# Performance work log

Hardware: AMD Instinct MI355X
Metric: run time of the kernel (lower is better)

The kernel has to match this reference:

```python
"""One layer of a hybrid diffusion / flow-matching backbone, run for two request groups with shared weights.

Trunk layer (pre-RMSNorm, adaLN modulation, plain residual adds):
  h = RMSNorm(x) * (1 + scale1) + shift1
  x = x + gate1 * W_o( sigmoid(za) * GQA_attn(h) + sigmoid(zr) * HGRN2_bidir(h) )
  h = RMSNorm(x) * (1 + scale2) + shift2
  x = x + gate2 * ConvFFN(h)
with one combined input projection feeding both token mixers and both merge gates.
Context tokens are modulated by c_ctx and read only context; latent tokens are modulated by c,
attend in one softmax to all latent keys (2-D axial rotary) plus all cached context keys, and
start each HGRN2 direction scan from that direction's final context state.

Inputs:
  x_prompt   (BATCH, SEQ, D_MODEL)            context tokens of new requests
  x_sample   (DEC_BATCH, DEC_SEQ, D_MODEL)    noisy latent tokens (grid width GRID_W)
  c          (DEC_BATCH, D_MODEL)             conditioning vector of the denoising requests
  cache_k    (DEC_BATCH, DEPTH, PAST_LEN, N_KV_HEADS, HEAD_DIM)  normalised context keys
  cache_v    (DEC_BATCH, DEPTH, PAST_LEN, N_KV_HEADS, HEAD_DIM)  context values
  state_hgrn (DEC_BATCH, DEPTH, 2, R_HEADS, R_DK, R_DV)          final context HGRN2 state [fwd, bwd]
  c_ctx (D_MODEL,) and the layer weights.
Outputs (tuple):
  y_prompt       (BATCH, SEQ, D_MODEL)
  y_sample       (DEC_BATCH, DEC_SEQ, D_MODEL)
  new_cache_k    (BATCH, DEPTH, SEQ, N_KV_HEADS, HEAD_DIM)
  new_cache_v    (BATCH, DEPTH, SEQ, N_KV_HEADS, HEAD_DIM)
  new_state_hgrn (BATCH, DEPTH, 2, R_HEADS, R_DK, R_DV)
"""
import jax, jax.numpy as jnp
from jax import lax
import numpy as np

D_MODEL = 1024
BATCH = 16
SEQ = 256
DEPTH = 1
DEC_BATCH = 8
DEC_SEQ = 2048
PAST_LEN = 512

GRID_W = 64
HEAD_DIM = 64
N_HEADS = D_MODEL // HEAD_DIM
N_KV_HEADS = N_HEADS // 4
KV_GROUP = N_HEADS // N_KV_HEADS
ROPE_THETA = 10000.0
Q_BLOCK = 128
R_DK = 128
R_HEADS = D_MODEL // R_DK
R_DV = D_MODEL // R_HEADS
CHUNK = 64
D_FF = 2816
EPS = 1e-6
ATT_W = N_HEADS * HEAD_DIM
KV_W = N_KV_HEADS * HEAD_DIM
REC_K = R_HEADS * R_DK
REC_V = R_HEADS * R_DV
IN_WIDTHS = (ATT_W, KV_W, KV_W, REC_K, REC_K, REC_K, REC_V, REC_V, D_MODEL, D_MODEL)
IN_W = sum(IN_WIDTHS)
IN_SPLITS = tuple(int(s) for s in np.cumsum(IN_WIDTHS)[:-1])


def rmsnorm(x, gain):
    xf = x.astype(jnp.float32)
    y = xf * lax.rsqrt(jnp.mean(xf * xf, axis=-1, keepdims=True) + EPS)
    return (y * gain.astype(jnp.float32)).astype(x.dtype)


def axial_angles(n_tokens):
    rows = n_tokens // GRID_W
    row = jnp.repeat(jnp.arange(rows, dtype=jnp.float32), GRID_W)
    col = jnp.tile(jnp.arange(GRID_W, dtype=jnp.float32), rows)
    half = HEAD_DIM // 2
    inv_freq = 1.0 / (ROPE_THETA ** (jnp.arange(0, half, 2, dtype=jnp.float32) / half))
    return row[:, None] * inv_freq, col[:, None] * inv_freq


def _rotate(xa, ang):
    x1, x2 = jnp.split(xa, 2, axis=-1)
    cos = jnp.cos(ang)[None, :, None, :]
    sin = jnp.sin(ang)[None, :, None, :]
    return jnp.concatenate([x1 * cos - x2 * sin, x1 * sin + x2 * cos], axis=-1)


def apply_axial_rope(x, ang_row, ang_col):
    xf = x.astype(jnp.float32)
    half = HEAD_DIM // 2
    return jnp.concatenate([_rotate(xf[..., :half], ang_row), _rotate(xf[..., half:], ang_col)], axis=-1).astype(x.dtype)


def block_attention(q, k, v):
    B, Lq = q.shape[0], q.shape[1]
    nb = Lq // Q_BLOCK
    qb = q.reshape(B, nb, Q_BLOCK, N_KV_HEADS, KV_GROUP, HEAD_DIM).transpose(1, 0, 2, 3, 4, 5)
    kf = k.astype(jnp.float32)
    vf = v.astype(jnp.float32)
    scale = HEAD_DIM ** -0.5

    def one_block(qblk):
        s = jnp.einsum("bqkgd,bskd->bkgqs", qblk.astype(jnp.float32), kf) * scale
        p = jax.nn.softmax(s, axis=-1)
        return jnp.einsum("bkgqs,bskd->bqkgd", p, vf)

    o = lax.map(one_block, qb)
    return o.transpose(1, 0, 2, 3, 4, 5).reshape(B, Lq, ATT_W).astype(q.dtype)


def chunk_recurrence(q, k, v, g, s0):
    B, L, H, _ = q.shape
    DV = v.shape[-1]
    nc = L // CHUNK

    def to_chunks(a):
        return a.reshape(B, nc, CHUNK, H, a.shape[-1]).transpose(1, 0, 3, 2, 4)

    causal = jnp.tril(jnp.ones((CHUNK, CHUNK), jnp.float32))

    def step(S, inp):
        qc, kc, vc, gc = inp
        b = jnp.cumsum(gc, axis=2)
        b_last = b[:, :, -1:, :]
        q_dec = qc * jnp.exp(b)
        k_dec = kc * jnp.exp(-b)
        scores = jnp.einsum("bhtk,bhsk->bhts", q_dec, k_dec) * causal
        o = jnp.einsum("bhts,bhsv->bhtv", scores, vc) + jnp.einsum("bhtk,bhkv->bhtv", q_dec, S)
        S_new = jnp.exp(b_last[:, :, 0, :])[..., None] * S + jnp.einsum("bhsk,bhsv->bhkv", kc * jnp.exp(b_last - b), vc)
        return S_new, o

    S_fin, o = lax.scan(step, s0.astype(jnp.float32), (to_chunks(q), to_chunks(k), to_chunks(v), to_chunks(g)))
    return o.transpose(1, 0, 3, 2, 4).reshape(B, L, H, DV), S_fin


def token_mixer(h, w_in, w_o, q_gain, k_gain, r_gain, lb, ang_row, ang_col, ctx_k, ctx_v, s0_fwd, s0_bwd):
    B, L, _ = h.shape
    f32 = jnp.float32
    aq, ak, av, rq, rf_fwd, rf_bwd, ri, rg, za, zr = jnp.split(h @ w_in, IN_SPLITS, axis=-1)
    q = rmsnorm(aq.reshape(B, L, N_HEADS, HEAD_DIM), q_gain)
    k = rmsnorm(ak.reshape(B, L, N_KV_HEADS, HEAD_DIM), k_gain)
    v = av.reshape(B, L, N_KV_HEADS, HEAD_DIM)
    if ctx_k is None:
        k_all, v_all = k, v
    else:
        q = apply_axial_rope(q, ang_row, ang_col)
        k = apply_axial_rope(k, ang_row, ang_col)
        k_all = jnp.concatenate([k, ctx_k.astype(k.dtype)], axis=1)
        v_all = jnp.concatenate([v, ctx_v.astype(v.dtype)], axis=1)
    attn = block_attention(q, k_all, v_all)
    rqf = jax.nn.silu(rq.astype(f32)).reshape(B, L, R_HEADS, R_DK) * (R_DK ** -0.5)
    rif = ri.astype(f32).reshape(B, L, R_HEADS, R_DV)

    def gates(zf, lb_d):
        f = lb_d + (1.0 - lb_d) * jax.nn.sigmoid(zf.astype(f32).reshape(B, L, R_HEADS, R_DK))
        return 1.0 - f, jnp.log(f)

    k_f, g_f = gates(rf_fwd, lb[0])
    k_b, g_b = gates(rf_bwd, lb[1])
    if s0_fwd is None:
        s0_fwd = jnp.zeros((B, R_HEADS, R_DK, R_DV), f32)
        s0_bwd = jnp.zeros((B, R_HEADS, R_DK, R_DV), f32)
    o_f, S_f = chunk_recurrence(rqf, k_f, rif, g_f, s0_fwd)
    o_b, S_b = chunk_recurrence(rqf[:, ::-1], k_b[:, ::-1], rif[:, ::-1], g_b[:, ::-1], s0_bwd)
    o_rec = rmsnorm(o_f + o_b[:, ::-1], r_gain) * jax.nn.silu(rg.astype(f32)).reshape(B, L, R_HEADS, R_DV)
    rec = o_rec.reshape(B, L, REC_V).astype(h.dtype)
    merged = jax.nn.sigmoid(za) * attn + jax.nn.sigmoid(zr) * rec
    return merged @ w_o, k, v, S_f, S_b


def conv_ffn(h, w_up, conv_w, conv_b, w_down):
    u = h @ w_up
    up = jnp.pad(u, ((0, 0), (1, 1), (0, 0)))
    u = up[:, :-2] * conv_w[0] + up[:, 1:-1] * conv_w[1] + up[:, 2:] * conv_w[2] + conv_b
    a, b = jnp.split(u, 2, axis=-1)
    return (jax.nn.silu(a) * b) @ w_down


def adaln(cond, w, b):
    mod = (jax.nn.silu(cond) @ w + b).reshape(cond.shape[0], 6, D_MODEL)
    return tuple(mod[:, i][:, None, :] for i in range(6))


def setup_inputs(seed: int = 0) -> dict:
    key = jax.random.key(seed)
    ks = jax.random.split(key, 24)
    d = D_MODEL

    def nrm(k, shape, s):
        return jax.random.normal(k, shape, jnp.float32) * s

    return {
        "x_prompt": nrm(ks[0], (BATCH, SEQ, d), 1.0),
        "x_sample": nrm(ks[1], (DEC_BATCH, DEC_SEQ, d), 1.0),
        "c": nrm(ks[2], (DEC_BATCH, d), 1.0),
        "cache_k": nrm(ks[3], (DEC_BATCH, DEPTH, PAST_LEN, N_KV_HEADS, HEAD_DIM), 1.0),
        "cache_v": nrm(ks[4], (DEC_BATCH, DEPTH, PAST_LEN, N_KV_HEADS, HEAD_DIM), 1.0),
        "state_hgrn": nrm(ks[5], (DEC_BATCH, DEPTH, 2, R_HEADS, R_DK, R_DV), 0.5),
        "c_ctx": nrm(ks[6], (d,), 1.0),
        "ada_w": nrm(ks[7], (DEPTH, d, 6 * d), 0.5 * d ** -0.5),
        "ada_b": nrm(ks[8], (DEPTH, 6 * d), 0.02),
        "norm1": 1.0 + nrm(ks[9], (DEPTH, d), 0.02),
        "norm2": 1.0 + nrm(ks[10], (DEPTH, d), 0.02),
        "w_in": nrm(ks[11], (DEPTH, d, IN_W), d ** -0.5),
        "q_norm": 1.0 + nrm(ks[12], (DEPTH, HEAD_DIM), 0.02),
        "k_norm": 1.0 + nrm(ks[13], (DEPTH, HEAD_DIM), 0.02),
        "hgrn_lb_logits": nrm(ks[14], (2, DEPTH + 1, REC_K), 0.1),
        "hgrn_norm": 1.0 + nrm(ks[15], (DEPTH, R_DV), 0.02),
        "w_o": nrm(ks[16], (DEPTH, d, d), d ** -0.5),
        "w_up": nrm(ks[17], (DEPTH, d, 2 * D_FF), d ** -0.5),
        "conv_w": nrm(ks[18], (DEPTH, 3, 2 * D_FF), 3 ** -0.5),
        "conv_b": nrm(ks[19], (DEPTH, 2 * D_FF), 0.02),
        "w_down": nrm(ks[20], (DEPTH, D_FF, d), D_FF ** -0.5),
        "final_norm": 1.0 + nrm(ks[21], (d,), 0.02),
    }


def reference(x_prompt, x_sample, c, cache_k, cache_v, state_hgrn, c_ctx, ada_w, ada_b, norm1, norm2,
              w_in, q_norm, k_norm, hgrn_lb_logits, hgrn_norm, w_o, w_up, conv_w, conv_b, w_down, final_norm):
    lb_all = jnp.cumsum(jax.nn.softmax(hgrn_lb_logits.astype(jnp.float32), axis=1), axis=1)
    ang_row, ang_col = axial_angles(x_sample.shape[1])
    xp, xs = x_prompt, x_sample
    new_k, new_v, new_s = [], [], []
    for l in range(DEPTH):
        lb = lb_all[:, l].reshape(2, R_HEADS, R_DK)
        sh1, sc1, g1, sh2, sc2, g2 = adaln(c_ctx[None, :], ada_w[l], ada_b[l])
        h = rmsnorm(xp, norm1[l]) * (1.0 + sc1) + sh1
        out, k_c, v_c, s_f, s_b = token_mixer(h, w_in[l], w_o[l], q_norm[l], k_norm[l], hgrn_norm[l], lb,
                                              None, None, None, None, None, None)
        xp = xp + g1 * out
        h = rmsnorm(xp, norm2[l]) * (1.0 + sc2) + sh2
        xp = xp + g2 * conv_ffn(h, w_up[l], conv_w[l], conv_b[l], w_down[l])
        new_k.append(k_c)
        new_v.append(v_c)
        new_s.append(jnp.stack([s_f, s_b], axis=1).astype(xp.dtype))
        sh1, sc1, g1, sh2, sc2, g2 = adaln(c, ada_w[l], ada_b[l])
        h = rmsnorm(xs, norm1[l]) * (1.0 + sc1) + sh1
        out, _, _, _, _ = token_mixer(h, w_in[l], w_o[l], q_norm[l], k_norm[l], hgrn_norm[l], lb,
                                      ang_row, ang_col, cache_k[:, l], cache_v[:, l],
                                      state_hgrn[:, l, 0], state_hgrn[:, l, 1])
        xs = xs + g1 * out
        h = rmsnorm(xs, norm2[l]) * (1.0 + sc2) + sh2
        xs = xs + g2 * conv_ffn(h, w_up[l], conv_w[l], conv_b[l], w_down[l])
    y_prompt = rmsnorm(xp, final_norm)
    y_sample = rmsnorm(xs, final_norm)
    new_cache_k = jnp.stack(new_k, axis=1)
    new_cache_v = jnp.stack(new_v, axis=1)
    new_state_hgrn = jnp.stack(new_s, axis=1)
    return (y_prompt, y_sample, new_cache_k, new_cache_v, new_state_hgrn)
```

## Files before the change

### kernel.hip

```cpp
#include <hip/hip_runtime.h>
#include <hip/hip_cooperative_groups.h>
#include <hip/hip_bf16.h>
#include <cstdio>
#include <cstdint>
#include <cmath>
namespace cg = cooperative_groups;

constexpr int DM = 1024, NPR = 4096  , MTOT = 20480, MH = 10240  ;
constexpr int INW = 8704, DFF = 2816, UPW = 5632;
constexpr int KVP = 256;
constexpr float EPS = 1e-6f;
constexpr float QSCALE = 0.125f * 1.4426950408889634f;

#define GAS __attribute__((address_space(1)))
#define LAS __attribute__((address_space(3)))
typedef unsigned short bf16_t;
typedef float f32x2 __attribute__((ext_vector_type(2)));
typedef unsigned u32x2 __attribute__((ext_vector_type(2)));
typedef float f32x16 __attribute__((ext_vector_type(16)));

__device__ __forceinline__ float bf2f(unsigned short h) { return __uint_as_float(((unsigned)h) << 16); }
__device__ __forceinline__ float bflo(unsigned w) { return __uint_as_float(w << 16); }
__device__ __forceinline__ float bfhi(unsigned w) { return __uint_as_float(w & 0xffff0000u); }
__device__ __forceinline__ float fsigmoid(float x) { return __builtin_amdgcn_rcpf(1.0f + __expf(-x)); }
// ... 542 lines not shown
  STEP(pB0,pB1,pA0,pA1,NT-1,false,false,false); RESC();
  { float sacc=pB0[0]+pB0[1]; _Pragma("unroll") for(int r=2;r<16;++r)sacc+=pB0[r]; _Pragma("unroll") for(int r=0;r<16;++r)sacc+=pB1[r]; l_reg+=sacc;
    pw0=(u32x4){PKW(pB0,0),PKW(pB0,2),PKW(pB0,4),PKW(pB0,6)};pw1=(u32x4){PKW(pB0,8),PKW(pB0,10),PKW(pB0,12),PKW(pB0,14)};pw2=(u32x4){PKW(pB1,0),PKW(pB1,2),PKW(pB1,4),PKW(pB1,6)};pw3=(u32x4){PKW(pB1,8),PKW(pB1,10),PKW(pB1,12),PKW(pB1,14)};
    SBAR(); pv(o,vb0+sl_cur,PAF(0),PAF(1),PAF(2),PAF(3)); }
  #undef PKW
  #undef PAF
  #undef VFR
  #undef PIN
  #undef MX3
  #undef GAPA
  #undef GAPB
  #undef EX
  #undef VRD
  #undef KRD
  #undef STEP
  #undef ENDW
  {auto rr=__builtin_amdgcn_permlane32_swap(__float_as_uint(l_reg),__float_as_uint(l_reg),false,false);l_reg=__uint_as_float(rr[0])+__uint_as_float(rr[1]);}
  if(hi==0)wsf[32+r32]=l_reg;asm volatile("s_waitcnt lgkmcnt(0)":::"memory");
  float rli[16];
  #pragma unroll
  for(int r=0;r<16;++r)rli[r]=__builtin_amdgcn_rcpf(wsf[32+crow(r,hi)]);
  bf16*Ow=Ou+(long)(wid*QBLK)*DM;
  { bf16*stg=(bf16*)(shm+LDS_OST)+wid*2048;
    #pragma unroll
    for(int r=0;r<16;++r){const int orow=crow(r,hi);
      #pragma unroll
      for(int d0=0;d0<2;++d0)stg[orow*64+d0*32+r32]=__float2bfloat16(o[d0][r]*rli[r]);}
    asm volatile("s_waitcnt lgkmcnt(0)":::"memory");
    #pragma unroll
    for(int i=0;i<4;++i){const int row=i*8+(lane>>3),ch=lane&7; const u32x4 v=*(const u32x4*)(stg+row*64+ch*8); if(wr_)ATTN_STORE16(Ow+(long)row*DM+ch*8,v);} }
  asm volatile("s_waitcnt lgkmcnt(0)\n\ts_barrier":::"memory");
  #undef DMA_K
  #undef DMA_V
  #undef CMASK
  #undef START
  #undef RESC
  #undef ROT
}
constexpr int ATTN_LDS_BYTES=LDS_BYTES;
#undef SBAR
#undef WAIT_BAR
}

#ifndef MK_SINGLE
#define MK_SINGLE 1
#endif
constexpr int NWAVES = 8, NTHR = 512;
constexpr size_t MiB = 1u << 20;
constexpr size_t WS_CTL = 0, WS_BAR = 8192, WS_MOD = 32768, WS_ROWSS = 262144, CTL_ZERO_BYTES = 262144 + 20480 * 4, WS_SHW = 1024 * 1024, WS_GAM = 1280 * 1024, WS_ROPE = 512 * 1024, WS_LBT = 528 * 1024, WS_MODB = 768 * 1024;
constexpr size_t WS_WIN = 2 * MiB, WS_WO = 19 * MiB, WS_WUP = 21 * MiB, WS_WDN = 32 * MiB;
constexpr size_t WS_H = 38 * MiB, WS_Q = 58 * MiB, WS_ZA = 78 * MiB, WS_RQ = 98 * MiB, WS_GF = 118 * MiB, WS_GB = 138 * MiB, WS_RI = 158 * MiB, WS_PP = 178 * MiB, WS_K = 243 * MiB, WS_V = 243 * MiB + 6400 * 1024;
constexpr size_t WS_U = 58 * MiB, WS_ACT = 168 * MiB, WS_H2 = 223 * MiB, WS_END = 256 * MiB;
constexpr int RING_BYTES = 131072, LDS_BYTES = 147456;
constexpr int N_PHASES = 21;

typedef unsigned v4u __attribute__((ext_vector_type(4)));
#define LDS_WAIT() asm volatile("s_waitcnt lgkmcnt(0)" ::: "memory")
__device__ __forceinline__ unsigned f2bf(float f) { unsigned u = __builtin_bit_cast(unsigned, f); return (u + 0x7fffu + ((u >> 16) & 1u)) >> 16; }
__device__ __forceinline__ unsigned pk2(float lo, float hi) { return pg8::cvt_pk_bf16(lo, hi); }

#define RLX_AGENT __ATOMIC_RELAXED, __HIP_MEMORY_SCOPE_AGENT
#define XB_TMO      128
#define XB_XCNT(j)  (256  + 64 * (j))
#define XB_XSUB(j)  (1280 + 64 * (j))
#define XB_XGEN(j)  (2304 + 64 * (j))
#define XB_TOP      3328
#define XB_TOPGEN   3392
#define XCD_BAR_WORDS 3456
#define XB_SPIN_CAP (1u << 18)

__device__ __forceinline__ unsigned xb_ld(unsigned* p)              { return __hip_atomic_load(p, __ATOMIC_RELAXED, __HIP_MEMORY_SCOPE_AGENT); }
__device__ __forceinline__ unsigned xb_add(unsigned* p, unsigned v) { return __hip_atomic_fetch_add(p, v, __ATOMIC_RELAXED, __HIP_MEMORY_SCOPE_AGENT); }
__device__ __forceinline__ unsigned xb_xcc_id() { return (unsigned)__builtin_amdgcn_s_getreg((3 << 11) | 20) & 0xFu; }
#define XB_SPIN(cond, bar) do { unsigned _sp = 0; while (cond) { __builtin_amdgcn_s_sleep(1); \
    if ((++_sp & 255u) == 0u) { if (xb_ld(&(bar)[XB_TMO])) break; if (_sp > XB_SPIN_CAP) { atomicAdd(&(bar)[XB_TMO], 1u); break; } } } } while (0)

struct XcdBarrier {
    unsigned* bar; unsigned x;
    volatile LAS unsigned* st;
};

__device__ __forceinline__ XcdBarrier xcd_barrier_post(unsigned* bar, volatile LAS unsigned* st) {
    XcdBarrier b; b.bar = bar; b.x = xb_xcc_id(); b.st = st;
    if (threadIdx.x == 0) (void)xb_add(&bar[XB_XCNT(b.x)], 1u);
    return b;
}
__device__ __forceinline__ void xcd_barrier_complete(unsigned* bar, unsigned x, unsigned& nloc, unsigned& nx) {
    const unsigned G = gridDim.x * gridDim.y * gridDim.z;
    unsigned sum, cnt, mine, sp = 0u;
    for (;;) {
        sum = 0u; cnt = 0u; mine = 0u;
#pragma unroll
        for (unsigned j = 0; j < 16; ++j) { const unsigned c = xb_ld(&bar[XB_XCNT(j)]); sum += c; cnt += (c > 0u) ? 1u : 0u; mine = (j == x) ? c : mine; }
        if (sum == G) break;
        __builtin_amdgcn_s_sleep(1);
        if ((++sp & 255u) == 0u) { if (xb_ld(&bar[XB_TMO])) break; if (sp > XB_SPIN_CAP) { atomicAdd(&bar[XB_TMO], 1u); break; } }
    }
    nloc = mine > 0u ? mine : 1u; nx = cnt > 0u ? cnt : 1u;
}

__device__ __forceinline__ void xcd_barrier(const XcdBarrier& b) {
    asm volatile("s_waitcnt vmcnt(0)" ::: "memory");
    __syncthreads();
    if (threadIdx.x == 0) {
        unsigned* bar = b.bar;
        __builtin_amdgcn_s_waitcnt(0);
        unsigned nloc = b.st[0], nx = b.st[1];
// ... 173 lines not shown
            f32x16 o;
#pragma unroll
            for (int r = 0; r < 16; ++r) o[r] = 0.f;
#pragma unroll
            for (int ks = 0; ks < 4; ++ks) {
                const pg8::bf16x8 af = *(const LAS pg8::bf16x8*)(lds + R_SC + (to * 32 + r32) * 144 + (16 * ks + 8 * hi) * 2);
                const pg8::bf16x8 bf = *(const LAS pg8::bf16x8*)(lds + R_VT + (dvo * 32 + r32) * 144 + (16 * ks + 8 * hi) * 2);
                o = __builtin_amdgcn_mfma_f32_32x32x16_bf16(af, bf, o, 0, 0, 0);
            }
#pragma unroll
            for (int ks = 0; ks < 8; ++ks) {
                const pg8::bf16x8 af = *(const LAS pg8::bf16x8*)(lds + R_QD + (to * 32 + r32) * 272 + (16 * ks + 8 * hi) * 2);
                const pg8::bf16x8 bf = *(const LAS pg8::bf16x8*)(lds + R_ST + (dvo * 32 + r32) * 272 + (16 * ks + 8 * hi) * 2);
                o = __builtin_amdgcn_mfma_f32_32x32x16_bf16(af, bf, o, 0, 0, 0);
            }
            if (wr_)
#pragma unroll
            for (int r = 0; r < 16; ++r) { const int t = to * 32 + crow(r, hi); G[(size_t)REC_ROW(c, t) * DM + colb + dvo * 32 + r32] = (bf16_t)f2bf(o[r]); }
            float dec[16];
#pragma unroll
            for (int r = 0; r < 16; ++r) dec[r] = *(const LAS float*)(lds + R_DEC + (kb * 32 + crow(r, hi)) * 4);
#pragma unroll
            for (int x = 0; x < 2; ++x)
#pragma unroll
                for (int r = 0; r < 16; ++r) S[x][r] *= dec[r];
#pragma unroll
            for (int ks = 0; ks < 4; ++ks) {
                const pg8::bf16x8 af = *(const LAS pg8::bf16x8*)(lds + R_K2T + (kb * 32 + r32) * 144 + (16 * ks + 8 * hi) * 2);
#pragma unroll
                for (int x = 0; x < 2; ++x) {
                    const pg8::bf16x8 bf = *(const LAS pg8::bf16x8*)(lds + R_VT + ((dvt0 + x) * 32 + r32) * 144 + (16 * ks + 8 * hi) * 2);
                    S[x] = __builtin_amdgcn_mfma_f32_32x32x16_bf16(af, bf, S[x], 0, 0, 0);
                }
            }
        }
        __syncthreads();
        REC_WRITE_ST();
    }
    if (sfin && wr_) {
#pragma unroll
        for (int x = 0; x < 2; ++x)
#pragma unroll
            for (int r = 0; r < 16; ++r) sfin[(size_t)(kb * 32 + crow(r, hi)) * 128 + (dvt0 + x) * 32 + r32] = S[x][r];
    }
#undef REC_WRITE_ST
#undef REC_ROW
#undef REC_LOAD
}

typedef const __attribute__((address_space(4))) Args* KArgs;
#define WSB(off) ((bf16_t*)(ws + (off)))
#define WSF(off) ((float*)(ws + (off)))
__device__ __forceinline__ bf16_t* h1_buf(unsigned char* ws, float* dout, int hfx) { return hfx ? (bf16_t*)(dout + (size_t)MH * DM) : WSB(WS_H); }
__device__ __forceinline__ void do_norm1(KArgs ap, int hfx, int gwb, int ngwb, int lane) {
    unsigned char* const ws = ap->ws; const float* xp = ap->in[0]; const float* xs = ap->in[1]; const float* adab = ap->in[8]; const float* mod = WSF(WS_MOD);
    bf16_t* Hd = h1_buf(ws, ap->out, hfx); bf16_t* Kb = WSB(WS_K); bf16_t* Vb = WSB(WS_V);
    for (int r = gwb; r < MH; r += ngwb) { const int grow = hfx * MH + r; const float* src = grow < NPR ? xp + (size_t)grow * DM : xs + (size_t)(grow - NPR) * DM;
        norm_row<0>(src, ap->in[9], mod + mod_of_row(grow) * 6144, adab, 0, 1024, Hd + (size_t)r * DM, nullptr, lane); }
    const int nb = hfx ? 5 : 3, b0 = hfx ? 3 : 0;
    for (int r = gwb; r < 2 * nb * 512; r += ngwb) { const int kv = r / (nb * 512), rr = r % (nb * 512), b = rr >> 9, p = rr & 511;
        const float* src = (kv ? ap->in[4] : ap->in[3]) + ((size_t)(b0 + b) * 512 + p) * KVP + 4 * lane;
        bf16_t* dst = (kv ? Vb : Kb) + (size_t)((hfx ? b * 2560 : NPR + b * 2560) + 2048 + p) * KVP + 4 * lane;
        const pg8::f32x4 v = *(const pg8::f32x4*)src; u32x2 wv; wv.x = pk2(v[0], v[1]); wv.y = pk2(v[2], v[3]); *(u32x2*)dst = wv; }
}
__device__ __forceinline__ void do_final(KArgs ap, int hfx, int gwb, int ngwb, int lane) {
    float* dout = ap->out;
    for (int r = gwb; r < MH; r += ngwb) { float* row = dout + (size_t)(hfx * MH + r) * DM; norm_row<1>(row, ap->in[21], nullptr, nullptr, 0, 0, nullptr, row, lane); }
}

__global__ void __launch_bounds__(NTHR, 2) fwd_mega(Args args) {
    extern __shared__ __attribute__((aligned(16))) unsigned char lds_raw[];
    LAS unsigned char* lds = (LAS unsigned char*)lds_raw;
    const int G = gridDim.x, bx = blockIdx.x, NGW = G * NWAVES;
#define PH_IDS() int tid = threadIdx.x; asm volatile("" : "+v"(tid)); const int lane = tid & 63, wave = __builtin_amdgcn_readfirstlane(tid >> 6), gw = bx * NWAVES + wave; (void)lane; (void)gw; \
    KArgs ap = (KArgs)__builtin_amdgcn_kernarg_segment_ptr(); asm volatile("" : "+s"(ap)); unsigned char* const ws = ap->ws; float* const dout = ap->out; (void)ws; (void)dout;
#define AIN(i) (ap->in[i])
    const int lo = args.ph_lo, hi_ph = args.ph_hi;
    volatile LAS unsigned* bst = (volatile LAS unsigned*)(lds + RING_BYTES + 64);
    if (threadIdx.x < 2) bst[threadIdx.x] = 0u;
    __syncthreads();
    XcdBarrier xbar = xcd_barrier_post((unsigned*)(args.ws + WS_BAR), bst);
    cg::grid_group grid = cg::this_grid();
#ifndef PHMASK
#define PHMASK 0xFFFF
#endif
#define PEN(j) (((PHMASK) >> (j)) & 1)
#ifndef DUPMASK
#define DUPMASK 0
#endif
#define DUP(j) (((DUPMASK) >> (j)) & 1)
#define IN(k) (lo <= (k) && (k) < hi_ph)
#define SEAM(k) do { if (IN(k) && IN((k) + 1)) { if (lo < 0) grid.sync();     xcd_barrier(xbar); } } while (0)

    if (PEN(10) && IN(0)) { PH_IDS(); p0_prep(ap, lds, gw, NGW, wave, lane); if (DUP(10)) p0_prep(ap, lds, gw, NGW, wave, lane, true); SEAM(0); }

    for (int hf = 0; hf < 2; ++hf) {
        const int pb = 1 + hf * 10;
        if (PEN(0) && IN(pb + 0) && hf == 0) { PH_IDS(); for (int rep_ = 0; rep_ <= DUP(0); ++rep_) {
            const float* adab = AIN(8); const float* mod = WSF(WS_MOD);
            do_norm1(ap, 0, gw, NGW, lane);
            if (hf == 0) { float* modb = WSF(WS_MODB); for (int i = gw * 64 + lane; i < 9 * 6144; i += NGW * 64) modb[i] = mod[i] + adab[i % 6144];
                float* gam = WSF(WS_GAM); const float* n2 = AIN(10); for (int i = gw * 64 + lane; i < 9 * 1024; i += NGW * 64) { const int b = i >> 10, cc = i & 1023; gam[i] = n2[cc] * (1.0f + mod[b * 6144 + 4096 + cc] + adab[4096 + cc]); }
                float* shw = WSF(WS_SHW); const bf16_t* WUP = WSB(WS_WUP);
                for (int p = gw; p < UPW; p += NGW) {
                    const v4u w0 = *(const v4u*)(WUP + (size_t)p * DM + 16 * lane), w1 = *(const v4u*)(WUP + (size_t)p * DM + 16 * lane + 8);
                    float wv[16];
#pragma unroll
                    for (int q = 0; q < 4; ++q) { wv[2 * q] = bflo(w0[q]); wv[2 * q + 1] = bfhi(w0[q]); wv[8 + 2 * q] = bflo(w1[q]); wv[8 + 2 * q + 1] = bfhi(w1[q]); }
                    const int T = p >> 8, pl = p & 255, lc = T * 256 + ((pl >> 5) & 3) * 64 + (pl >> 7) * 32 + (pl & 31);
#pragma unroll 1
                    for (int b = 0; b < 9; ++b) { float s = 0.f;
#pragma unroll
                        for (int q = 0; q < 4; ++q) { const pg8::f32x4 a = *(const pg8::f32x4*)(mod + b * 6144 + 3072 + 16 * lane + 4 * q) + *(const pg8::f32x4*)(adab + 3072 + 16 * lane + 4 * q);
                            s += a[0] * wv[4 * q] + a[1] * wv[4 * q + 1] + a[2] * wv[4 * q + 2] + a[3] * wv[4 * q + 3]; }
                        s = wave_sum(s); if (lane == 0) shw[b * UPW + lc] = s; }
                }
            }
            }
            SEAM(pb + 0);
        }
        if (PEN(1) && IN(pb + 1)) { PH_IDS(); for (int rep_ = 0; rep_ <= DUP(1); ++rep_) {
            pg8::Gemm g{h1_buf(ws, dout, hf), WSB(WS_WIN), MH, INW, DM}; pg8::StaticOrder S; S.init(MH, INW, G, bx);
            float* nck = dout + (size_t)MTOT * DM; float* ncv = nck + (size_t)NPR * KVP;
            pg8::EpiInProj E{WSB(WS_Q), WSB(WS_K), WSB(WS_V), WSB(WS_RQ), WSB(WS_GF), WSB(WS_GB), WSB(WS_RI), WSB(WS_ZA), WSB(WS_PP), nck, ncv, AIN(12), AIN(13), WSF(WS_LBT), WSF(WS_ROPE), hf};
            pg8::gemm_phase<pg8::EpiInProj, pg8::StaticOrder, true, true>(lds, g, S, E);
            if (hf == 1) { const int rem = ((MH / 256) * (INW / 256)) % G;
                if (bx >= rem) do_final(ap, 0, (bx - rem) * NWAVES + wave, (G - rem) * NWAVES, lane); }
            }
            SEAM(pb + 1);
        }
        if (PEN(2) && IN(pb + 2)) { PH_IDS(); for (int rep_ = 0; rep_ <= DUP(2); ++rep_) {
            const int nlong = hf ? 80 : 48, nbig = hf ? 640 : 384, nshort = hf ? 0 : 256, nsmall = hf ? 0 : 256;
#ifndef DUPREC
#define DUPREC 0
#endif
#ifndef DUPATT
#define DUPATT 0
#endif
            const int ndl = DUPREC ? nlong : 0, nda = DUPATT ? nbig : 0;
            const int ntot = ndl + nda + nlong + nbig + nshort + nsmall;
            LAS int* slot = (LAS int*)(lds + RING_BYTES); unsigned* ctl = (unsigned*)(ws + WS_CTL);
            bf16_t* Qb = WSB(WS_Q); bf16_t* Kb = WSB(WS_K); bf16_t* Vb = WSB(WS_V); bf16_t* RQ = WSB(WS_RQ); bf16_t* GF = WSB(WS_GF); bf16_t* GB = WSB(WS_GB); bf16_t* RI = WSB(WS_RI);
            float* nst = dout + (size_t)MTOT * DM + 2 * (size_t)NPR * KVP;
            for (;;) {
                __syncthreads();
                if (tid == 0) *slot = (int)atomicAdd(ctl + 64 * hf + ((DUP(2) && rep_ == 0) ? 16 : 0), 1u);
                __syncthreads();
                int it = *slot;
                if (it >= ntot) break;
                bool wr = !(DUP(2) && rep_ == 0);
                if (it < ndl) wr = false; else { it -= ndl; if (it < nda) { wr = false; it += nlong; } else it -= nda; }
                if (it < nlong) {
                    const int b = it >> 4, rh = (it >> 1) & 7, dir = it & 1; const int bglob = hf ? 3 + b : b;
                    rec_scan(lds, RQ, dir ? GB : GF, RI, (hf ? 0 : NPR) + b * 2048, 2048, rh, dir, AIN(5) + (size_t)((bglob * 2 + dir) * 8 + rh) * 16384, nullptr, wr);
                } else if ((it -= nlong) < nbig) {
                    const int gq = it & 3, qb = (it >> 2) & 7, kvh = (it >> 5) & 3, b = it >> 7, h = kvh * 4 + gq;
                    const int lrow0 = (hf ? 0 : NPR) + b * 2048 + qb * 256, kvr0 = (hf ? 0 : NPR) + b * 2560;
                    attn_body::attn_unit<8>((const attn_body::bf16*)(Qb + (size_t)lrow0 * DM + h * 64), (const attn_body::bf16*)(Kb + (size_t)kvr0 * KVP + kvh * 64), (const attn_body::bf16*)(Vb + (size_t)kvr0 * KVP + kvh * 64),
                                            (attn_body::bf16*)(Qb + (size_t)lrow0 * DM + h * 64), 40, (char*)lds_raw, wr);
                } else if ((it -= nbig) < nshort) {
                    const int seq = it >> 4, rh = (it >> 1) & 7, dir = it & 1;
                    rec_scan(lds, RQ, dir ? GB : GF, RI, seq * 256, 256, rh, dir, nullptr, nst + (size_t)((seq * 2 + dir) * 8 + rh) * 16384, wr);
                } else {
                    it -= nshort; const int seq = it >> 4, h = it & 15, kvh = h >> 2;
                    attn_body::attn_unit<8>((const attn_body::bf16*)(Qb + (size_t)(seq * 256) * DM + h * 64), (const attn_body::bf16*)(Kb + (size_t)(seq * 256) * KVP + kvh * 64), (const attn_body::bf16*)(Vb + (size_t)(seq * 256) * KVP + kvh * 64),
                                            (attn_body::bf16*)(Qb + (size_t)(seq * 256) * DM + h * 64), 4, (char*)lds_raw, wr);
                }
            }
            if (DUP(2) && rep_ == 0) xcd_barrier(xbar);
            }
            SEAM(pb + 2);
        }
        if (PEN(3) && IN(pb + 3)) { PH_IDS(); for (int rep_ = 0; rep_ <= DUP(3); ++rep_) {
            const float* hg = AIN(15); bf16_t* Qb = WSB(WS_Q); bf16_t* ZA = WSB(WS_ZA); bf16_t* GF = WSB(WS_GF); bf16_t* GB = WSB(WS_GB); bf16_t* PP = WSB(WS_PP); bf16_t* H = WSB(WS_H);
            for (int r = gw; r < MH; r += NGW) {
                const size_t off = (size_t)r * DM + 16 * lane;
                v4u o[2], z[2], f[2], bq[2], p[2];
#pragma unroll
                for (int e = 0; e < 2; ++e) { o[e] = *(const v4u*)(Qb + off + 8 * e); z[e] = *(const v4u*)(ZA + off + 8 * e); f[e] = *(const v4u*)(GF + off + 8 * e); bq[e] = *(const v4u*)(GB + off + 8 * e); p[e] = *(const v4u*)(PP + off + 8 * e); }
                float s[16]; float ss = 0.f;
#pragma unroll
                for (int e = 0; e < 2; ++e)
#pragma unroll
                    for (int q = 0; q < 4; ++q) { s[8 * e + 2 * q] = bflo(f[e][q]) + bflo(bq[e][q]); s[8 * e + 2 * q + 1] = bfhi(f[e][q]) + bfhi(bq[e][q]); }
#pragma unroll
                for (int q = 0; q < 16; ++q) ss += s[q] * s[q];
                ss += __shfl_xor(ss, 1); ss += __shfl_xor(ss, 2); ss += __shfl_xor(ss, 4);
                const float rs = __builtin_amdgcn_rsqf(ss * (1.0f / 128.0f) + EPS);
                const int gc = (16 * lane) & 127;
                v4u outw[2];
#pragma unroll
                for (int e = 0; e < 2; ++e)
#pragma unroll
                    for (int q = 0; q < 4; ++q) {
                        const int i0 = 8 * e + 2 * q;
                        const float m0 = bflo(o[e][q]) * bflo(z[e][q]) + bflo(p[e][q]) * (s[i0] * rs * hg[gc + i0]);
                        const float m1 = bfhi(o[e][q]) * bfhi(z[e][q]) + bfhi(p[e][q]) * (s[i0 + 1] * rs * hg[gc + i0 + 1]);
                        outw[e][q] = pk2(m0, m1);
                    }
                *(v4u*)(H + off) = outw[0]; *(v4u*)(H + off + 8) = outw[1];
            }
            }
            SEAM(pb + 3);
        }
        if (PEN(4) && IN(pb + 4)) { PH_IDS(); for (int rep_ = 0; rep_ <= DUP(4); ++rep_) {
            pg8::Gemm g{WSB(WS_H), WSB(WS_WO), MH, DM, DM}; pg8::StaticOrder S; S.init(MH, DM, G, bx);
            pg8::EpiResidW E{AIN(0), AIN(1), dout, WSF(WS_MODB), WSF(WS_GAM), WSB(WS_H2), WSF(WS_ROWSS), 2048, hf};
            pg8::gemm_phase<pg8::EpiResidW, pg8::StaticOrder, true, true>(lds, g, S, E);
            }
            SEAM(pb + 4);
        }
        if (PEN(6) && IN(pb + 6)) { PH_IDS(); for (int rep_ = 0; rep_ <= DUP(6); ++rep_) {
            pg8::Gemm g{WSB(WS_H2), WSB(WS_WUP), MH, UPW, DM}; pg8::StaticOrder S; S.init(MH, UPW, G, bx);
            pg8::EpiUp E{WSB(WS_U), UPW, WSF(WS_ROWSS), WSF(WS_SHW), hf};
            pg8::gemm_phase<pg8::EpiUp, pg8::StaticOrder, true, true>(lds, g, S, E);
            }
            SEAM(pb + 6);
        }
        if (PEN(7) && IN(pb + 7)) { PH_IDS(); for (int rep_ = 0; rep_ <= DUP(7); ++rep_) {
            const float* cw = AIN(18); const float* cb = AIN(19); const bf16_t* U = WSB(WS_U); bf16_t* ACT = WSB(WS_ACT);
            for (int item = gw; item < (MH / 16) * 11; item += NGW) {
                const int run = item / 11, st = item - run * 11, r0 = run * 16, grow0 = hf * MH + r0;
                const int t0 = grow0 < NPR ? (grow0 & 255) : ((grow0 - NPR) & 2047); const int Ls = grow0 < NPR ? 256 : 2048;
                const int c = (st * 64 + lane) * 4;
                const pg8::f32x4 wa0 = *(const pg8::f32x4*)(cw + c), wa1 = *(const pg8::f32x4*)(cw + UPW + c), wa2 = *(const pg8::f32x4*)(cw + 2 * UPW + c), ba = *(const pg8::f32x4*)(cb + c);
                const pg8::f32x4 wb0 = *(const pg8::f32x4*)(cw + DFF + c), wb1 = *(const pg8::f32x4*)(cw + UPW + DFF + c), wb2 = *(const pg8::f32x4*)(cw + 2 * UPW + DFF + c), bb = *(const pg8::f32x4*)(cb + DFF + c);
                const bf16_t* up = U + (size_t)r0 * UPW + c;
                u32x2 pa = {0u, 0u}, pb2 = {0u, 0u};
                if (t0 > 0) { pa = *(const u32x2*)(up - UPW); pb2 = *(const u32x2*)(up - UPW + DFF); }
                u32x2 ca = *(const u32x2*)(up), cb2 = *(const u32x2*)(up + DFF);
#pragma unroll
                for (int i = 0; i < 16; ++i) {
                    u32x2 na = {0u, 0u}, nb = {0u, 0u};
                    if (t0 + i < Ls - 1) { na = *(const u32x2*)(up + (size_t)(i + 1) * UPW); nb = *(const u32x2*)(up + (size_t)(i + 1) * UPW + DFF); }
                    pg8::f32x4 a, b;
                    a[0] = wa0[0] * bflo(pa.x) + wa1[0] * bflo(ca.x) + wa2[0] * bflo(na.x) + ba[0]; a[1] = wa0[1] * bfhi(pa.x) + wa1[1] * bfhi(ca.x) + wa2[1] * bfhi(na.x) + ba[1];
                    a[2] = wa0[2] * bflo(pa.y) + wa1[2] * bflo(ca.y) + wa2[2] * bflo(na.y) + ba[2]; a[3] = wa0[3] * bfhi(pa.y) + wa1[3] * bfhi(ca.y) + wa2[3] * bfhi(na.y) + ba[3];
                    b[0] = wb0[0] * bflo(pb2.x) + wb1[0] * bflo(cb2.x) + wb2[0] * bflo(nb.x) + bb[0]; b[1] = wb0[1] * bfhi(pb2.x) + wb1[1] * bfhi(cb2.x) + wb2[1] * bfhi(nb.x) + bb[1];
                    b[2] = wb0[2] * bflo(pb2.y) + wb1[2] * bflo(cb2.y) + wb2[2] * bflo(nb.y) + bb[2]; b[3] = wb0[3] * bfhi(pb2.y) + wb1[3] * bfhi(cb2.y) + wb2[3] * bfhi(nb.y) + bb[3];
                    u32x2 wv; wv.x = pk2(fsilu(a[0]) * b[0], fsilu(a[1]) * b[1]); wv.y = pk2(fsilu(a[2]) * b[2], fsilu(a[3]) * b[3]);
                    *(u32x2*)(ACT + (size_t)(r0 + i) * DFF + c) = wv;
                    pa = ca; pb2 = cb2; ca = na; cb2 = nb;
                }
            }
            }
            SEAM(pb + 7);
        }
        if (PEN(8) && IN(pb + 8)) { PH_IDS(); for (int rep_ = 0; rep_ <= DUP(8); ++rep_) {
            pg8::Gemm g{WSB(WS_ACT), WSB(WS_WDN), MH, DM, DFF}; pg8::StaticOrder S; S.init(MH, DM, G, bx);
            pg8::EpiResid E{dout, dout + (size_t)NPR * DM, dout, WSF(WS_MODB), 5120, hf};
            pg8::gemm_phase<pg8::EpiResid, pg8::StaticOrder, true, true>(lds, g, S, E);
            if (hf == 0) { const int nun = (MH / 256) * (DM / 256); const int first = nun < G ? nun : 0;
                if (bx >= first) do_norm1(ap, 1, (bx - first) * NWAVES + wave, (G - first) * NWAVES, lane); }
            }
            SEAM(pb + 8);
        }
        if (PEN(9) && IN(pb + 9) && hf == 1) { PH_IDS(); do_final(ap, 1, gw, NGW, lane); }
    }
#undef IN
#undef SEAM
}

extern "C" void kernel_launch(void* const* d_in, const int* in_sizes, int n_in, void* d_out, int out_size, void* d_ws, size_t ws_size, hipStream_t stream) {
    static int grid = 0;
    if (grid == 0) {
        if (n_in != 22 || ws_size < WS_END) { fprintf(stderr, "kernel_launch: unexpected n_in %d / ws_size %zu\n", n_in, ws_size); grid = -1; return; }
        int dev = 0, cus = 0, per_cu = 0;
        hipGetDevice(&dev); hipDeviceGetAttribute(&cus, hipDeviceAttributeMultiprocessorCount, dev);
        if (hipFuncSetAttribute((const void*)fwd_mega, hipFuncAttributeMaxDynamicSharedMemorySize, LDS_BYTES) != hipSuccess) { fprintf(stderr, "kernel_launch: hipFuncSetAttribute failed\n"); grid = -1; return; }
        if (hipOccupancyMaxActiveBlocksPerMultiprocessor(&per_cu, (const void*)fwd_mega, NTHR, LDS_BYTES) != hipSuccess || per_cu < 1) { fprintf(stderr, "kernel_launch: occupancy query says %d\n", per_cu); per_cu = 1; }
        (void)hipGetLastError();
        grid = cus;
    }
    if (grid < 0) return;
    hipMemsetAsync((char*)d_ws + WS_CTL, 0, CTL_ZERO_BYTES, stream);
    Args a{};
    for (int i = 0; i < 22; ++i) a.in[i] = (const float*)d_in[i];
    a.out = (float*)d_out; a.ws = (unsigned char*)d_ws;
#if MK_SINGLE
    a.ph_lo = 0; a.ph_hi = N_PHASES;
    void* kargs[] = {&a};
    hipError_t e = hipLaunchCooperativeKernel((const void*)fwd_mega, dim3(grid), dim3(NTHR), kargs, LDS_BYTES, stream);
    if (e != hipSuccess) fprintf(stderr, "kernel_launch: cooperative launch failed: %s (grid %d)\n", hipGetErrorString(e), grid);
#else
    for (int p = 0; p < N_PHASES; ++p) { a.ph_lo = p; a.ph_hi = p + 1; hipLaunchKernelGGL(fwd_mega, dim3(grid), dim3(NTHR), LDS_BYTES, stream, a); }
#endif
}
```

Baseline: 1.620 ms.

## Interleave the two request-group halves in one flattened phase schedule

```diff
diff --git a/kernel.hip b/kernel.hip
--- a/kernel.hip
+++ b/kernel.hip
@@ -618,7 +618,7 @@
 constexpr size_t WS_H = 38 * MiB, WS_Q = 58 * MiB, WS_ZA = 78 * MiB, WS_RQ = 98 * MiB, WS_GF = 118 * MiB, WS_GB = 138 * MiB, WS_RI = 158 * MiB, WS_PP = 178 * MiB, WS_K = 243 * MiB, WS_V = 243 * MiB + 6400 * 1024;
 constexpr size_t WS_U = 58 * MiB, WS_ACT = 168 * MiB, WS_H2 = 223 * MiB, WS_END = 256 * MiB;
 constexpr int RING_BYTES = 131072, LDS_BYTES = 147456;
-constexpr int N_PHASES = 21;
+constexpr int N_PHASES = 15;
 
 typedef unsigned v4u __attribute__((ext_vector_type(4)));
 #define LDS_WAIT() asm volatile("s_waitcnt lgkmcnt(0)" ::: "memory")
@@ -898,13 +898,13 @@
 #define WSB(off) ((bf16_t*)(ws + (off)))
 #define WSF(off) ((float*)(ws + (off)))
 __device__ __forceinline__ bf16_t* h1_buf(unsigned char* ws, float* dout, int hfx) { return hfx ? (bf16_t*)(dout + (size_t)MH * DM) : WSB(WS_H); }
-__device__ __forceinline__ void do_norm1(KArgs ap, int hfx, int gwb, int ngwb, int lane) {
+__device__ __forceinline__ void do_norm1(KArgs ap, int hfx, int gwb, int ngwb, int lane, bool rows, bool cache) {
     unsigned char* const ws = ap->ws; const float* xp = ap->in[0]; const float* xs = ap->in[1]; const float* adab = ap->in[8]; const float* mod = WSF(WS_MOD);
     bf16_t* Hd = h1_buf(ws, ap->out, hfx); bf16_t* Kb = WSB(WS_K); bf16_t* Vb = WSB(WS_V);
-    for (int r = gwb; r < MH; r += ngwb) { const int grow = hfx * MH + r; const float* src = grow < NPR ? xp + (size_t)grow * DM : xs + (size_t)(grow - NPR) * DM;
+    if (rows) for (int r = gwb; r < MH; r += ngwb) { const int grow = hfx * MH + r; const float* src = grow < NPR ? xp + (size_t)grow * DM : xs + (size_t)(grow - NPR) * DM;
         norm_row<0>(src, ap->in[9], mod + mod_of_row(grow) * 6144, adab, 0, 1024, Hd + (size_t)r * DM, nullptr, lane); }
     const int nb = hfx ? 5 : 3, b0 = hfx ? 3 : 0;
-    for (int r = gwb; r < 2 * nb * 512; r += ngwb) { const int kv = r / (nb * 512), rr = r % (nb * 512), b = rr >> 9, p = rr & 511;
+    if (cache) for (int r = gwb; r < 2 * nb * 512; r += ngwb) { const int kv = r / (nb * 512), rr = r % (nb * 512), b = rr >> 9, p = rr & 511;
         const float* src = (kv ? ap->in[4] : ap->in[3]) + ((size_t)(b0 + b) * 512 + p) * KVP + 4 * lane;
         bf16_t* dst = (kv ? Vb : Kb) + (size_t)((hfx ? b * 2560 : NPR + b * 2560) + 2048 + p) * KVP + 4 * lane;
         const pg8::f32x4 v = *(const pg8::f32x4*)src; u32x2 wv; wv.x = pk2(v[0], v[1]); wv.y = pk2(v[2], v[3]); *(u32x2*)dst = wv; }
@@ -938,13 +938,12 @@
 #define IN(k) (lo <= (k) && (k) < hi_ph)
 #define SEAM(k) do { if (IN(k) && IN((k) + 1)) { if (lo < 0) grid.sync();     xcd_barrier(xbar); } } while (0)
 
-    if (PEN(10) && IN(0)) { PH_IDS(); p0_prep(ap, lds, gw, NGW, wave, lane); if (DUP(10)) p0_prep(ap, lds, gw, NGW, wave, lane, true); SEAM(0); }
-
-    for (int hf = 0; hf < 2; ++hf) {
-        const int pb = 1 + hf * 10;
-        if (PEN(0) && IN(pb + 0) && hf == 0) { PH_IDS(); for (int rep_ = 0; rep_ <= DUP(0); ++rep_) {
+    if (IN(0)) { PH_IDS(); p0_prep(ap, lds, gw, NGW, wave, lane); SEAM(0); }
+
+    if (IN(1)) { PH_IDS(); const int hf = 0; const int rep_ = 0; (void)hf; (void)rep_;
+
             const float* adab = AIN(8); const float* mod = WSF(WS_MOD);
-            do_norm1(ap, 0, gw, NGW, lane);
+            do_norm1(ap, 0, gw, NGW, lane, true, true);
             if (hf == 0) { float* modb = WSF(WS_MODB); for (int i = gw * 64 + lane; i < 9 * 6144; i += NGW * 64) modb[i] = mod[i] + adab[i % 6144];
                 float* gam = WSF(WS_GAM); const float* n2 = AIN(10); for (int i = gw * 64 + lane; i < 9 * 1024; i += NGW * 64) { const int b = i >> 10, cc = i & 1023; gam[i] = n2[cc] * (1.0f + mod[b * 6144 + 4096 + cc] + adab[4096 + cc]); }
                 float* shw = WSF(WS_SHW); const bf16_t* WUP = WSB(WS_WUP);
@@ -962,20 +961,20 @@
                         s = wave_sum(s); if (lane == 0) shw[b * UPW + lc] = s; }
                 }
             }
-            }
-            SEAM(pb + 0);
-        }
-        if (PEN(1) && IN(pb + 1)) { PH_IDS(); for (int rep_ = 0; rep_ <= DUP(1); ++rep_) {
+            SEAM(1);
+    }
+    if (IN(2)) { PH_IDS(); const int hf = 0; const int rep_ = 0; (void)hf; (void)rep_;
+
             pg8::Gemm g{h1_buf(ws, dout, hf), WSB(WS_WIN), MH, INW, DM}; pg8::StaticOrder S; S.init(MH, INW, G, bx);
             float* nck = dout + (size_t)MTOT * DM; float* ncv = nck + (size_t)NPR * KVP;
             pg8::EpiInProj E{WSB(WS_Q), WSB(WS_K), WSB(WS_V), WSB(WS_RQ), WSB(WS_GF), WSB(WS_GB), WSB(WS_RI), WSB(WS_ZA), WSB(WS_PP), nck, ncv, AIN(12), AIN(13), WSF(WS_LBT), WSF(WS_ROPE), hf};
             pg8::gemm_phase<pg8::EpiInProj, pg8::StaticOrder, true, true>(lds, g, S, E);
-            if (hf == 1) { const int rem = ((MH / 256) * (INW / 256)) % G;
-                if (bx >= rem) do_final(ap, 0, (bx - rem) * NWAVES + wave, (G - rem) * NWAVES, lane); }
-            }
-            SEAM(pb + 1);
-        }
-        if (PEN(2) && IN(pb + 2)) { PH_IDS(); for (int rep_ = 0; rep_ <= DUP(2); ++rep_) {
+            { const int rem = ((MH / 256) * (INW / 256)) % G;
+              if (bx >= rem) do_norm1(ap, 1, (bx - rem) * NWAVES + wave, (G - rem) * NWAVES, lane, true, false); }
+            SEAM(2);
+    }
+    if (IN(3)) { PH_IDS(); const int hf = 0; const int rep_ = 0; (void)hf; (void)rep_;
+
             const int nlong = hf ? 80 : 48, nbig = hf ? 640 : 384, nshort = hf ? 0 : 256, nsmall = hf ? 0 : 256;
 #ifndef DUPREC
 #define DUPREC 0
@@ -1014,10 +1013,10 @@
                 }
             }
             if (DUP(2) && rep_ == 0) xcd_barrier(xbar);
-            }
-            SEAM(pb + 2);
-        }
-        if (PEN(3) && IN(pb + 3)) { PH_IDS(); for (int rep_ = 0; rep_ <= DUP(3); ++rep_) {
+            SEAM(3);
+    }
+    if (IN(4)) { PH_IDS(); const int hf = 0; const int rep_ = 0; (void)hf; (void)rep_;
+
             const float* hg = AIN(15); bf16_t* Qb = WSB(WS_Q); bf16_t* ZA = WSB(WS_ZA); bf16_t* GF = WSB(WS_GF); bf16_t* GB = WSB(WS_GB); bf16_t* PP = WSB(WS_PP); bf16_t* H = WSB(WS_H);
             for (int r = gw; r < MH; r += NGW) {
                 const size_t off = (size_t)r * DM + 16 * lane;
@@ -1046,24 +1045,106 @@
                     }
                 *(v4u*)(H + off) = outw[0]; *(v4u*)(H + off + 8) = outw[1];
             }
-            }
-            SEAM(pb + 3);
-        }
-        if (PEN(4) && IN(pb + 4)) { PH_IDS(); for (int rep_ = 0; rep_ <= DUP(4); ++rep_) {
-            pg8::Gemm g{WSB(WS_H), WSB(WS_WO), MH, DM, DM}; pg8::StaticOrder S; S.init(MH, DM, G, bx);
-            pg8::EpiResidW E{AIN(0), AIN(1), dout, WSF(WS_MODB), WSF(WS_GAM), WSB(WS_H2), WSF(WS_ROWSS), 2048, hf};
-            pg8::gemm_phase<pg8::EpiResidW, pg8::StaticOrder, true, true>(lds, g, S, E);
-            }
-            SEAM(pb + 4);
-        }
-        if (PEN(6) && IN(pb + 6)) { PH_IDS(); for (int rep_ = 0; rep_ <= DUP(6); ++rep_) {
+            do_norm1(ap, 1, gw, NGW, lane, false, true);
+            SEAM(4);
+    }
+    if (IN(5)) { PH_IDS(); const int hf = 1; const int rep_ = 0; (void)hf; (void)rep_;
+
+            pg8::Gemm g{h1_buf(ws, dout, hf), WSB(WS_WIN), MH, INW, DM}; pg8::StaticOrder S; S.init(MH, INW, G, bx);
+            float* nck = dout + (size_t)MTOT * DM; float* ncv = nck + (size_t)NPR * KVP;
+            pg8::EpiInProj E{WSB(WS_Q), WSB(WS_K), WSB(WS_V), WSB(WS_RQ), WSB(WS_GF), WSB(WS_GB), WSB(WS_RI), WSB(WS_ZA), WSB(WS_PP), nck, ncv, AIN(12), AIN(13), WSF(WS_LBT), WSF(WS_ROPE), hf};
+            pg8::gemm_phase<pg8::EpiInProj, pg8::StaticOrder, true, true>(lds, g, S, E);
+            { const int rem = ((MH / 256) * (INW / 256)) % G;
+              if (bx >= rem) {
+            { pg8::Gemm g{WSB(WS_H), WSB(WS_WO), MH, DM, DM}; pg8::StaticOrder S; S.init(MH, DM, G - rem, bx - rem);
+              pg8::EpiResidW E{AIN(0), AIN(1), dout, WSF(WS_MODB), WSF(WS_GAM), WSB(WS_H2), WSF(WS_ROWSS), 2048, 0};
+              pg8::gemm_phase<pg8::EpiResidW, pg8::StaticOrder, true, true>(lds, g, S, E); }
+              } }
+            SEAM(5);
+    }
+    if (IN(6)) { PH_IDS(); const int hf = 1; const int rep_ = 0; (void)hf; (void)rep_;
+
+            const int nlong = hf ? 80 : 48, nbig = hf ? 640 : 384, nshort = hf ? 0 : 256, nsmall = hf ? 0 : 256;
+#ifndef DUPREC
+#define DUPREC 0
+#endif
+#ifndef DUPATT
+#define DUPATT 0
+#endif
+            const int ndl = DUPREC ? nlong : 0, nda = DUPATT ? nbig : 0;
+            const int ntot = ndl + nda + nlong + nbig + nshort + nsmall;
+            LAS int* slot = (LAS int*)(lds + RING_BYTES); unsigned* ctl = (unsigned*)(ws + WS_CTL);
+            bf16_t* Qb = WSB(WS_Q); bf16_t* Kb = WSB(WS_K); bf16_t* Vb = WSB(WS_V); bf16_t* RQ = WSB(WS_RQ); bf16_t* GF = WSB(WS_GF); bf16_t* GB = WSB(WS_GB); bf16_t* RI = WSB(WS_RI);
+            float* nst = dout + (size_t)MTOT * DM + 2 * (size_t)NPR * KVP;
+            for (;;) {
+                __syncthreads();
+                if (tid == 0) *slot = (int)atomicAdd(ctl + 64 * hf + ((DUP(2) && rep_ == 0) ? 16 : 0), 1u);
+                __syncthreads();
+                int it = *slot;
+                if (it >= ntot) break;
+                bool wr = !(DUP(2) && rep_ == 0);
+                if (it < ndl) wr = false; else { it -= ndl; if (it < nda) { wr = false; it += nlong; } else it -= nda; }
+                if (it < nlong) {
+                    const int b = it >> 4, rh = (it >> 1) & 7, dir = it & 1; const int bglob = hf ? 3 + b : b;
+                    rec_scan(lds, RQ, dir ? GB : GF, RI, (hf ? 0 : NPR) + b * 2048, 2048, rh, dir, AIN(5) + (size_t)((bglob * 2 + dir) * 8 + rh) * 16384, nullptr, wr);
+                } else if ((it -= nlong) < nbig) {
+                    const int gq = it & 3, qb = (it >> 2) & 7, kvh = (it >> 5) & 3, b = it >> 7, h = kvh * 4 + gq;
+                    const int lrow0 = (hf ? 0 : NPR) + b * 2048 + qb * 256, kvr0 = (hf ? 0 : NPR) + b * 2560;
+                    attn_body::attn_unit<8>((const attn_body::bf16*)(Qb + (size_t)lrow0 * DM + h * 64), (const attn_body::bf16*)(Kb + (size_t)kvr0 * KVP + kvh * 64), (const attn_body::bf16*)(Vb + (size_t)kvr0 * KVP + kvh * 64),
+                                            (attn_body::bf16*)(Qb + (size_t)lrow0 * DM + h * 64), 40, (char*)lds_raw, wr);
+                } else if ((it -= nbig) < nshort) {
+                    const int seq = it >> 4, rh = (it >> 1) & 7, dir = it & 1;
+                    rec_scan(lds, RQ, dir ? GB : GF, RI, seq * 256, 256, rh, dir, nullptr, nst + (size_t)((seq * 2 + dir) * 8 + rh) * 16384, wr);
+                } else {
+                    it -= nshort; const int seq = it >> 4, h = it & 15, kvh = h >> 2;
+                    attn_body::attn_unit<8>((const attn_body::bf16*)(Qb + (size_t)(seq * 256) * DM + h * 64), (const attn_body::bf16*)(Kb + (size_t)(seq * 256) * KVP + kvh * 64), (const attn_body::bf16*)(Vb + (size_t)(seq * 256) * KVP + kvh * 64),
+                                            (attn_body::bf16*)(Qb + (size_t)(seq * 256) * DM + h * 64), 4, (char*)lds_raw, wr);
+                }
+            }
+            if (DUP(2) && rep_ == 0) xcd_barrier(xbar);
+            SEAM(6);
+    }
+    if (IN(7)) { PH_IDS(); const int hf = 1; const int rep_ = 0; (void)hf; (void)rep_;
+
+            const float* hg = AIN(15); bf16_t* Qb = WSB(WS_Q); bf16_t* ZA = WSB(WS_ZA); bf16_t* GF = WSB(WS_GF); bf16_t* GB = WSB(WS_GB); bf16_t* PP = WSB(WS_PP); bf16_t* H = WSB(WS_H);
+            for (int r = gw; r < MH; r += NGW) {
+                const size_t off = (size_t)r * DM + 16 * lane;
+                v4u o[2], z[2], f[2], bq[2], p[2];
+#pragma unroll
+                for (int e = 0; e < 2; ++e) { o[e] = *(const v4u*)(Qb + off + 8 * e); z[e] = *(const v4u*)(ZA + off + 8 * e); f[e] = *(const v4u*)(GF + off + 8 * e); bq[e] = *(const v4u*)(GB + off + 8 * e); p[e] = *(const v4u*)(PP + off + 8 * e); }
+                float s[16]; float ss = 0.f;
+#pragma unroll
+                for (int e = 0; e < 2; ++e)
+#pragma unroll
+                    for (int q = 0; q < 4; ++q) { s[8 * e + 2 * q] = bflo(f[e][q]) + bflo(bq[e][q]); s[8 * e + 2 * q + 1] = bfhi(f[e][q]) + bfhi(bq[e][q]); }
+#pragma unroll
+                for (int q = 0; q < 16; ++q) ss += s[q] * s[q];
+                ss += __shfl_xor(ss, 1); ss += __shfl_xor(ss, 2); ss += __shfl_xor(ss, 4);
+                const float rs = __builtin_amdgcn_rsqf(ss * (1.0f / 128.0f) + EPS);
+                const int gc = (16 * lane) & 127;
+                v4u outw[2];
+#pragma unroll
+                for (int e = 0; e < 2; ++e)
+#pragma unroll
+                    for (int q = 0; q < 4; ++q) {
+                        const int i0 = 8 * e + 2 * q;
+                        const float m0 = bflo(o[e][q]) * bflo(z[e][q]) + bflo(p[e][q]) * (s[i0] * rs * hg[gc + i0]);
+                        const float m1 = bfhi(o[e][q]) * bfhi(z[e][q]) + bfhi(p[e][q]) * (s[i0 + 1] * rs * hg[gc + i0 + 1]);
+                        outw[e][q] = pk2(m0, m1);
+                    }
+                *(v4u*)(H + off) = outw[0]; *(v4u*)(H + off + 8) = outw[1];
+            }
+            SEAM(7);
+    }
+    if (IN(8)) { PH_IDS(); const int hf = 0; const int rep_ = 0; (void)hf; (void)rep_;
+
             pg8::Gemm g{WSB(WS_H2), WSB(WS_WUP), MH, UPW, DM}; pg8::StaticOrder S; S.init(MH, UPW, G, bx);
             pg8::EpiUp E{WSB(WS_U), UPW, WSF(WS_ROWSS), WSF(WS_SHW), hf};
             pg8::gemm_phase<pg8::EpiUp, pg8::StaticOrder, true, true>(lds, g, S, E);
-            }
-            SEAM(pb + 6);
-        }
-        if (PEN(7) && IN(pb + 7)) { PH_IDS(); for (int rep_ = 0; rep_ <= DUP(7); ++rep_) {
+            SEAM(8);
+    }
+    if (IN(9)) { PH_IDS(); const int hf = 0; const int rep_ = 0; (void)hf; (void)rep_;
+
             const float* cw = AIN(18); const float* cb = AIN(19); const bf16_t* U = WSB(WS_U); bf16_t* ACT = WSB(WS_ACT);
             for (int item = gw; item < (MH / 16) * 11; item += NGW) {
                 const int run = item / 11, st = item - run * 11, r0 = run * 16, grow0 = hf * MH + r0;
@@ -1089,20 +1170,68 @@
                     pa = ca; pb2 = cb2; ca = na; cb2 = nb;
                 }
             }
-            }
-            SEAM(pb + 7);
-        }
-        if (PEN(8) && IN(pb + 8)) { PH_IDS(); for (int rep_ = 0; rep_ <= DUP(8); ++rep_) {
+            SEAM(9);
+    }
+    if (IN(10)) { PH_IDS(); const int hf = 0; (void)hf;
+            const int nun = (MH / 256) * (DM / 256); const int first = nun < G ? nun : 0;
+            if (first == 0 || bx < first) {
+
             pg8::Gemm g{WSB(WS_ACT), WSB(WS_WDN), MH, DM, DFF}; pg8::StaticOrder S; S.init(MH, DM, G, bx);
             pg8::EpiResid E{dout, dout + (size_t)NPR * DM, dout, WSF(WS_MODB), 5120, hf};
             pg8::gemm_phase<pg8::EpiResid, pg8::StaticOrder, true, true>(lds, g, S, E);
-            if (hf == 0) { const int nun = (MH / 256) * (DM / 256); const int first = nun < G ? nun : 0;
-                if (bx >= first) do_norm1(ap, 1, (bx - first) * NWAVES + wave, (G - first) * NWAVES, lane); }
-            }
-            SEAM(pb + 8);
-        }
-        if (PEN(9) && IN(pb + 9) && hf == 1) { PH_IDS(); do_final(ap, 1, gw, NGW, lane); }
-    }
+            }
+            if (bx >= first) {
+            { pg8::Gemm g{WSB(WS_H), WSB(WS_WO), MH, DM, DM}; pg8::StaticOrder S; S.init(MH, DM, G - first, bx - first);
+              pg8::EpiResidW E{AIN(0), AIN(1), dout, WSF(WS_MODB), WSF(WS_GAM), WSB(WS_H2), WSF(WS_ROWSS), 2048, 1};
+              pg8::gemm_phase<pg8::EpiResidW, pg8::StaticOrder, true, true>(lds, g, S, E); }
+            }
+            SEAM(10);
+    }
+    if (IN(11)) { PH_IDS(); const int hf = 1; const int rep_ = 0; (void)hf; (void)rep_;
+
+            pg8::Gemm g{WSB(WS_H2), WSB(WS_WUP), MH, UPW, DM}; pg8::StaticOrder S; S.init(MH, UPW, G, bx);
+            pg8::EpiUp E{WSB(WS_U), UPW, WSF(WS_ROWSS), WSF(WS_SHW), hf};
+            pg8::gemm_phase<pg8::EpiUp, pg8::StaticOrder, true, true>(lds, g, S, E);
+            { const int rem = ((MH / 256) * (UPW / 256)) % G; if (bx >= rem) do_final(ap, 0, (bx - rem) * NWAVES + wave, (G - rem) * NWAVES, lane); }
+            SEAM(11);
+    }
+    if (IN(12)) { PH_IDS(); const int hf = 1; const int rep_ = 0; (void)hf; (void)rep_;
+
+            const float* cw = AIN(18); const float* cb = AIN(19); const bf16_t* U = WSB(WS_U); bf16_t* ACT = WSB(WS_ACT);
+            for (int item = gw; item < (MH / 16) * 11; item += NGW) {
+                const int run = item / 11, st = item - run * 11, r0 = run * 16, grow0 = hf * MH + r0;
+                const int t0 = grow0 < NPR ? (grow0 & 255) : ((grow0 - NPR) & 2047); const int Ls = grow0 < NPR ? 256 : 2048;
+                const int c = (st * 64 + lane) * 4;
+                const pg8::f32x4 wa0 = *(const pg8::f32x4*)(cw + c), wa1 = *(const pg8::f32x4*)(cw + UPW + c), wa2 = *(const pg8::f32x4*)(cw + 2 * UPW + c), ba = *(const pg8::f32x4*)(cb + c);
+                const pg8::f32x4 wb0 = *(const pg8::f32x4*)(cw + DFF + c), wb1 = *(const pg8::f32x4*)(cw + UPW + DFF + c), wb2 = *(const pg8::f32x4*)(cw + 2 * UPW + DFF + c), bb = *(const pg8::f32x4*)(cb + DFF + c);
+                const bf16_t* up = U + (size_t)r0 * UPW + c;
+                u32x2 pa = {0u, 0u}, pb2 = {0u, 0u};
+                if (t0 > 0) { pa = *(const u32x2*)(up - UPW); pb2 = *(const u32x2*)(up - UPW + DFF); }
+                u32x2 ca = *(const u32x2*)(up), cb2 = *(const u32x2*)(up + DFF);
+#pragma unroll
+                for (int i = 0; i < 16; ++i) {
+                    u32x2 na = {0u, 0u}, nb = {0u, 0u};
+                    if (t0 + i < Ls - 1) { na = *(const u32x2*)(up + (size_t)(i + 1) * UPW); nb = *(const u32x2*)(up + (size_t)(i + 1) * UPW + DFF); }
+                    pg8::f32x4 a, b;
+                    a[0] = wa0[0] * bflo(pa.x) + wa1[0] * bflo(ca.x) + wa2[0] * bflo(na.x) + ba[0]; a[1] = wa0[1] * bfhi(pa.x) + wa1[1] * bfhi(ca.x) + wa2[1] * bfhi(na.x) + ba[1];
+                    a[2] = wa0[2] * bflo(pa.y) + wa1[2] * bflo(ca.y) + wa2[2] * bflo(na.y) + ba[2]; a[3] = wa0[3] * bfhi(pa.y) + wa1[3] * bfhi(ca.y) + wa2[3] * bfhi(na.y) + ba[3];
+                    b[0] = wb0[0] * bflo(pb2.x) + wb1[0] * bflo(cb2.x) + wb2[0] * bflo(nb.x) + bb[0]; b[1] = wb0[1] * bfhi(pb2.x) + wb1[1] * bfhi(cb2.x) + wb2[1] * bfhi(nb.x) + bb[1];
+                    b[2] = wb0[2] * bflo(pb2.y) + wb1[2] * bflo(cb2.y) + wb2[2] * bflo(nb.y) + bb[2]; b[3] = wb0[3] * bfhi(pb2.y) + wb1[3] * bfhi(cb2.y) + wb2[3] * bfhi(nb.y) + bb[3];
+                    u32x2 wv; wv.x = pk2(fsilu(a[0]) * b[0], fsilu(a[1]) * b[1]); wv.y = pk2(fsilu(a[2]) * b[2], fsilu(a[3]) * b[3]);
+                    *(u32x2*)(ACT + (size_t)(r0 + i) * DFF + c) = wv;
+                    pa = ca; pb2 = cb2; ca = na; cb2 = nb;
+                }
+            }
+            SEAM(12);
+    }
+    if (IN(13)) { PH_IDS(); const int hf = 1; const int rep_ = 0; (void)hf; (void)rep_;
+
+            pg8::Gemm g{WSB(WS_ACT), WSB(WS_WDN), MH, DM, DFF}; pg8::StaticOrder S; S.init(MH, DM, G, bx);
+            pg8::EpiResid E{dout, dout + (size_t)NPR * DM, dout, WSF(WS_MODB), 5120, hf};
+            pg8::gemm_phase<pg8::EpiResid, pg8::StaticOrder, true, true>(lds, g, S, E);
+            SEAM(13);
+    }
+    if (IN(14)) { PH_IDS(); do_final(ap, 1, gw, NGW, lane); }
 #undef IN
 #undef SEAM
 }
```

Result: faster. 1.571 ms (-3.0%).
